# Optimization experiments

Measured on AMD Instinct MI355X. Metric: run time of the kernel, lower is better.

## Reference

```python
import jax
import jax.numpy as jnp
from jax import lax
import numpy as np

D_MODEL = 1024
BATCH = 4
SEQ = 4096
DEPTH = 2
DEC_BATCH = 16
DEC_SEQ = 64
PAST_LEN = 2048

CHUNK = 64
N_META = 16
RMS_EPS = 1e-6
N_HEADS = 8
HEAD_DIM = 64
ATTN_WIDTH = N_HEADS * HEAD_DIM
ROT_DIM = HEAD_DIM // 4
ROPE_THETA = 500000.0
IDX_HEADS = 4
IDX_DIM = 64
TOPK_MAX = 256
QBLOCK = 128
PAD_CHUNK = 2 ** 30
LRU_WIDTH = 512
LRU_BLOCKS = 8
LRU_BLOCK_DIM = LRU_WIDTH // LRU_BLOCKS
CONV_WIDTH = 4
LRU_C = 8.0
POOL_WIDTH = 512
POOL_WINDOWS = (2, 4, 8, 16)
POOL_GROUPS = 4
POOL_GROUP_DIM = POOL_WIDTH // POOL_GROUPS
POOL_HIST = 15
N_BRANCH = 3
BRANCH_WIDTH = 512
COL_SIZES = (ATTN_WIDTH, ATTN_WIDTH, ATTN_WIDTH, ATTN_WIDTH, IDX_HEADS * IDX_DIM, IDX_DIM, IDX_HEADS,
             LRU_WIDTH, LRU_WIDTH, POOL_WIDTH, POOL_WIDTH, N_BRANCH * D_MODEL)
N_IN = 4 * ATTN_WIDTH + IDX_HEADS * IDX_DIM + IDX_DIM + IDX_HEADS + 2 * LRU_WIDTH + 2 * POOL_WIDTH + N_BRANCH * D_MODEL


def rmsnorm(x, g):
    xf = x.astype(jnp.float32)
    y = xf * lax.rsqrt(jnp.mean(xf * xf, axis=-1, keepdims=True) + RMS_EPS) * g.astype(jnp.float32)
    return y.astype(x.dtype)


def rope(x, pos):
    half = ROT_DIM // 2
    inv = ROPE_THETA ** (-jnp.arange(0, ROT_DIM, 2, dtype=jnp.float32) / ROT_DIM)
    ang = pos.astype(jnp.float32)[:, None] * inv[None, :]
    cos = jnp.cos(ang)[None, :, None, :]
    sin = jnp.sin(ang)[None, :, None, :]
    xf = x.astype(jnp.float32)
    x1 = xf[..., :half]
    x2 = xf[..., half:ROT_DIM]
    out = jnp.concatenate([x1 * cos - x2 * sin, x2 * cos + x1 * sin, xf[..., ROT_DIM:]], axis=-1)
    return out.astype(x.dtype)


def sparse_attention(q, k, v, qi, ki, wi, q_chunk, k_chunk, topk):
    B, T = q.shape[0], q.shape[1]
    blk = min(QBLOCK, T)
    nb = -(-T // blk)
    pad = nb * blk - T

    def to_blocks(a):
        a = jnp.pad(a, [(0, 0), (0, pad)] + [(0, 0)] * (a.ndim - 2))
        return jnp.moveaxis(a.reshape((B, nb, blk) + a.shape[2:]), 1, 0)

    qc = jnp.pad(q_chunk, (0, pad), constant_values=PAD_CHUNK).reshape(nb, blk)
    scale = HEAD_DIM ** -0.5

    def block(args):
        qb, qib, wib, qcb = args
        s_idx = jax.nn.relu(jnp.einsum('bthd,bsd->bths', qib, ki))
        score = jnp.einsum('bth,bths->bts', wib, s_idx).astype(jnp.float32)
        ok = k_chunk[None, :] <= qcb[:, None]
        score = jnp.where(ok[None], score, -jnp.inf)
        top_val, top_idx = lax.top_k(score, topk)
        valid = jnp.isfinite(top_val)
        kg = jax.vmap(lambda kk, ii: kk[ii])(k, top_idx)
        vg = jax.vmap(lambda vv, ii: vv[ii])(v, top_idx)
        logits = jnp.einsum('bthd,btjhd->bthj', qb, kg).astype(jnp.float32) * scale
        logits = jnp.where(valid[:, :, None, :], logits, -jnp.inf)
        p = jax.nn.softmax(logits, axis=-1).astype(v.dtype)
        return jnp.einsum('bthj,btjhd->bthd', p, vg)

    out = lax.map(block, (to_blocks(q), to_blocks(qi), to_blocks(wi), qc))
    out = jnp.moveaxis(out, 0, 1).reshape((B, nb * blk) + out.shape[3:])
    return out[:, :T]


def rglru(xb, conv_st, h0, conv_w, conv_b, wa, ba, wx, bx, lam):
    B, T, W = xb.shape
    xp = jnp.concatenate([conv_st.astype(xb.dtype), xb], axis=1)
    xc = conv_b + xp[:, 0:T] * conv_w[0]
    for j in range(1, CONV_WIDTH):
        xc = xc + xp[:, j:j + T] * conv_w[j]
    xblk = xc.reshape(B, T, LRU_BLOCKS, LRU_BLOCK_DIM)
    r = jax.nn.sigmoid(jnp.einsum('btnc,ncd->btnd', xblk, wa).reshape(B, T, W) + ba)
    i = jax.nn.sigmoid(jnp.einsum('btnc,ncd->btnd', xblk, wx).reshape(B, T, W) + bx)
    log_a = -LRU_C * r.astype(jnp.float32) * jax.nn.softplus(-lam.astype(jnp.float32))
    a = jnp.exp(log_a)
    b = jnp.sqrt(-jnp.expm1(2.0 * log_a)) * (i * xc).astype(jnp.float32)
    b = b.at[:, 0].add(a[:, 0] * h0.astype(jnp.float32))

    def combine(e1, e2):
        a1, b1 = e1
        a2, b2 = e2
        return a1 * a2, a2 * b1 + b2

    _, h = lax.associative_scan(combine, (a, b), axis=1)
    return h.astype(xb.dtype), xp[:, -(CONV_WIDTH - 1):], h[:, -1].astype(xb.dtype)


def pool_mix(xc, pool_st, n_hist, pool_w, pool_scale):
    B, T, W = xc.shape
    xp = jnp.concatenate([pool_st.astype(xc.dtype), xc], axis=1).astype(jnp.float32)
    cs = jnp.concatenate([jnp.zeros((B, 1, W), jnp.float32), jnp.cumsum(xp, axis=1)], axis=1)
    t = jnp.arange(T)
    outs = []
    for g, w in enumerate(POOL_WINDOWS):
        sl = slice(g * POOL_GROUP_DIM, (g + 1) * POOL_GROUP_DIM)
        upper = cs[:, POOL_HIST + 1:POOL_HIST + 1 + T, sl]
        lower = cs[:, POOL_HIST + 1 - w:POOL_HIST + 1 - w + T, sl]
        cnt = jnp.minimum(w, t + 1 + n_hist).astype(jnp.float32)[None, :, None]
        outs.append((upper - lower) / cnt)
    pooled = jnp.concatenate(outs, axis=-1) - xp[:, POOL_HIST:]
    mixed = jnp.einsum('btgc,gcd->btgd', pooled.reshape(B, T, POOL_GROUPS, POOL_GROUP_DIM),
                       pool_w.astype(jnp.float32)).reshape(B, T, W) * pool_scale.astype(jnp.float32)
    return mixed.astype(xc.dtype), xp[:, -POOL_HIST:].astype(xc.dtype)


def mixer_layer(x, pos, q_chunk, k_chunk, topk, n_hist, k_past, v_past, ki_past, conv_st, lru_st, pool_st,
                norm_g, w_in, conv_w, conv_b, lru_wa, lru_ba, lru_wx, lru_bx, lru_lambda, pool_w, pool_scale,
                w_branch_out, w_out):
    B, T, _ = x.shape
    hn = rmsnorm(x, norm_g)
    proj = jnp.einsum('btd,dn->btn', hn, w_in)
    splits = np.cumsum(COL_SIZES)[:-1].tolist()
    q, k, v, ga, qi, ki, wi, xb, gb, xc, gc, gm = jnp.split(proj, splits, axis=-1)
    q = rope(q.reshape(B, T, N_HEADS, HEAD_DIM), pos)
    k = rope(k.reshape(B, T, N_HEADS, HEAD_DIM), pos)
    v = v.reshape(B, T, N_HEADS, HEAD_DIM)
    qi = rope(qi.reshape(B, T, IDX_HEADS, IDX_DIM), pos)
    ki = rope(ki[:, :, None, :], pos)[:, :, 0]
    k_all = jnp.concatenate([k_past.astype(k.dtype), k], axis=1)
    v_all = jnp.concatenate([v_past.astype(v.dtype), v], axis=1)
    ki_all = jnp.concatenate([ki_past.astype(ki.dtype), ki], axis=1)
    attn = sparse_attention(q, k_all, v_all, qi, ki_all, wi, q_chunk, k_chunk, topk).reshape(B, T, ATTN_WIDTH)
    y_a = attn * jax.nn.silu(ga)
    hb, conv_new, lru_new = rglru(xb, conv_st, lru_st, conv_w, conv_b, lru_wa, lru_ba, lru_wx, lru_bx, lru_lambda)
    y_b = hb * jax.nn.silu(gb)
    hc, pool_new = pool_mix(xc, pool_st, n_hist, pool_w, pool_scale)
    y_c = hc * jax.nn.silu(gc)
    branches = jnp.stack([y_a, y_b, y_c], axis=2)
    proj_b = jnp.einsum('btnc,ncd->btnd', branches, w_branch_out)
    gates = jax.nn.sigmoid(gm.reshape(B, T, N_BRANCH, D_MODEL))
    merged = jnp.sum(gates * proj_b, axis=2)
    out = x + jnp.einsum('btd,de->bte', merged, w_out)
    return out, (k, v, ki, conv_new, lru_new, pool_new)


def run_trunk(x, pos, q_chunk, k_chunk, topk, n_hist, k_past, v_past, ki_past, conv_st, lru_st, pool_st,
              norm_g, w_in, conv_w, conv_b, lru_wa, lru_ba, lru_wx, lru_bx, lru_lambda, pool_w, pool_scale,
              w_branch_out, w_out, final_norm_g):
    news = [[], [], [], [], [], []]
    for l in range(DEPTH):
        x, new = mixer_layer(x, pos, q_chunk, k_chunk, topk, n_hist, k_past[l], v_past[l], ki_past[l],
                             conv_st[l], lru_st[l], pool_st[l], norm_g[l], w_in[l], conv_w[l], conv_b[l],
                             lru_wa[l], lru_ba[l], lru_wx[l], lru_bx[l], lru_lambda[l], pool_w[l],
                             pool_scale[l], w_branch_out[l], w_out[l])
        for lst, arr in zip(news, new):
            lst.append(arr)
    y = rmsnorm(x, final_norm_g)
    k_n, v_n, ki_n, conv_n, lru_n, pool_n = [jnp.stack(lst) for lst in news]
    return y, k_n, v_n, ki_n, conv_n, lru_n, pool_n


def setup_inputs(seed: int = 0) -> dict:
    key = jax.random.key(seed)
    ks = jax.random.split(key, 24)
    f32 = jnp.float32
    nrm = lambda k, shape, s: jax.random.normal(k, shape, f32) * s
    u = jax.random.uniform(ks[16], (DEPTH, LRU_WIDTH), f32, minval=0.9, maxval=0.999)
    a0 = u ** (1.0 / LRU_C)
    lru_lambda = jnp.log(a0) - jnp.log1p(-a0)
    return {
        'x_prompt': nrm(ks[0], (BATCH, SEQ, D_MODEL), 1.0),
        'x_sample': nrm(ks[1], (DEC_BATCH, DEC_SEQ, D_MODEL), 1.0),
        'cache_k': nrm(ks[2], (DEPTH, DEC_BATCH, PAST_LEN, N_HEADS, HEAD_DIM), 1.0),
        'cache_v': nrm(ks[3], (DEPTH, DEC_BATCH, PAST_LEN, N_HEADS, HEAD_DIM), 1.0),
        'cache_kidx': nrm(ks[4], (DEPTH, DEC_BATCH, PAST_LEN, IDX_DIM), 1.0),
        'state_conv': nrm(ks[5], (DEPTH, DEC_BATCH, CONV_WIDTH - 1, LRU_WIDTH), 1.0),
        'state_lru': nrm(ks[6], (DEPTH, DEC_BATCH, LRU_WIDTH), 0.5),
        'state_pool': nrm(ks[7], (DEPTH, DEC_BATCH, POOL_HIST, POOL_WIDTH), 1.0),
        'meta_tokens': nrm(ks[8], (N_META, D_MODEL), 1.0),
        'norm_g': 1.0 + nrm(ks[9], (DEPTH, D_MODEL), 0.02),
        'w_in': nrm(ks[10], (DEPTH, D_MODEL, N_IN), D_MODEL ** -0.5),
        'conv_w': nrm(ks[11], (DEPTH, CONV_WIDTH, LRU_WIDTH), CONV_WIDTH ** -0.5),
        'conv_b': nrm(ks[12], (DEPTH, LRU_WIDTH), 0.01),
        'lru_wa': nrm(ks[13], (DEPTH, LRU_BLOCKS, LRU_BLOCK_DIM, LRU_BLOCK_DIM), LRU_BLOCK_DIM ** -0.5),
        'lru_ba': nrm(ks[14], (DEPTH, LRU_WIDTH), 0.01),
        'lru_wx': nrm(ks[15], (DEPTH, LRU_BLOCKS, LRU_BLOCK_DIM, LRU_BLOCK_DIM), LRU_BLOCK_DIM ** -0.5),
        'lru_bx': nrm(ks[17], (DEPTH, LRU_WIDTH), 0.01),
        'lru_lambda': lru_lambda,
        'pool_w': nrm(ks[18], (DEPTH, POOL_GROUPS, POOL_GROUP_DIM, POOL_GROUP_DIM), POOL_GROUP_DIM ** -0.5),
        'pool_scale': 1.0 + nrm(ks[19], (DEPTH, POOL_WIDTH), 0.02),
        'w_branch_out': nrm(ks[20], (DEPTH, N_BRANCH, BRANCH_WIDTH, D_MODEL), BRANCH_WIDTH ** -0.5),
        'w_out': nrm(ks[21], (DEPTH, D_MODEL, D_MODEL), D_MODEL ** -0.5),
        'final_norm_g': 1.0 + nrm(ks[22], (D_MODEL,), 0.02),
    }


def reference(x_prompt, x_sample, cache_k, cache_v, cache_kidx, state_conv, state_lru, state_pool,
              meta_tokens, norm_g, w_in, conv_w, conv_b, lru_wa, lru_ba, lru_wx, lru_bx, lru_lambda,
              pool_w, pool_scale, w_branch_out, w_out, final_norm_g):
    weights = (norm_g, w_in, conv_w, conv_b, lru_wa, lru_ba, lru_wx, lru_bx, lru_lambda, pool_w, pool_scale,
               w_branch_out, w_out, final_norm_g)
# ... rest of the reference not shown
```

## Files before the change

kernel.hip:

```cpp
#include <hip/hip_runtime.h>
#include <hip/hip_cooperative_groups.h>
#include <stdint.h>
#include <cstdio>
namespace cg = cooperative_groups;
#ifndef PROBE
#define PROBE 0
#endif

typedef unsigned short bfr;
typedef __attribute__((ext_vector_type(8))) short bf16x8;
typedef __attribute__((ext_vector_type(4))) float f32x4;
typedef __attribute__((ext_vector_type(2))) float f32x2;
typedef __attribute__((ext_vector_type(2))) __bf16 bf2_t;
#define DI __device__ __forceinline__
#define MFMA16(a, b, c) __builtin_amdgcn_mfma_f32_16x16x32_bf16((a), (b), (c), 0, 0, 0)

constexpr int DM = 1024;
constexpr int NB_P = 4, T_P = 4112, SEQ_P = 4096, NMETA = 16;
constexpr int NB_S = 16, T_S = 64, PAST = 2048, S_S = 2112;
constexpr int ROWS_P = NB_P * T_P;
constexpr int ROWS = ROWS_P + NB_S * T_S;
constexpr int MPAD = 17536;
constexpr int NIN = 7492, NPAD = 7552;
constexpr int KP_PAD = 4128;
// ... 42 lines not shown
constexpr size_t W_KBP = al256(W_GM + (size_t)MPAD * 3072 * 2);
constexpr size_t W_VTP = al256(W_KBP + (size_t)NB_P * KP_PAD * 512 * 2);
constexpr size_t W_KIBP = al256(W_VTP + (size_t)NB_P * 512 * KP_PAD * 2);
constexpr size_t W_KBS = al256(W_KIBP + (size_t)NB_P * KP_PAD * 64 * 2);
constexpr size_t W_VTS = al256(W_KBS + (size_t)NB_S * S_S * 512 * 2);
constexpr size_t W_KIBS = al256(W_VTS + (size_t)NB_S * 512 * S_S * 2);
constexpr size_t W_MASK = al256(W_KIBS + (size_t)NB_S * S_S * 64 * 2);
constexpr size_t W_AGG = al256(W_MASK + (size_t)ROWS * MW * 4);
constexpr size_t W_KMAX = al256(W_AGG + (size_t)NB_P * NTILE_P * 512 * 2 * 4);
constexpr size_t W_END = al256(W_KMAX + 1024);

struct Params {
  const float *x_prompt, *x_sample, *cache_k, *cache_v, *cache_kidx, *state_conv, *state_lru, *state_pool, *meta,
      *norm_g, *w_in, *conv_w, *conv_b, *lru_wa, *lru_ba, *lru_wx, *lru_bx, *lru_lambda, *pool_w, *pool_scale,
      *w_branch_out, *w_out, *final_g;
  float* out;
  char* ws;
};

extern __shared__ __attribute__((aligned(128))) char smem[];
__shared__ int sh_item;
__shared__ int sh_xinfo[4];

DI bfr f2bf(float x) {
  unsigned u = __float_as_uint(x);
  u += 0x7fffu + ((u >> 16) & 1u);
  return (bfr)(u >> 16);
}
DI float bf2f(bfr b) { return __uint_as_float(((unsigned)b) << 16); }
DI unsigned pack2(float a, float b) {
  f32x2 v = {a, b};
  bf2_t r = __builtin_convertvector(v, bf2_t);
  return __builtin_bit_cast(unsigned, r);
}
DI float sigm(float x) { return 1.f / (1.f + __expf(-x)); }
DI float silu(float x) { return x / (1.f + __expf(-x)); }
DI int get_tid() {
  int t = threadIdx.x;
  asm volatile("" : "+v"(t));
  return t;
}
DI unsigned sortable(float f) {
  unsigned u = __float_as_uint(f);
  return (u & 0x80000000u) ? ~u : (u | 0x80000000u);
}
DI void decode_row(int row, int& isP, int& sq, int& t) {
  if (row < ROWS_P) { isP = 1; sq = row / T_P; t = row - sq * T_P; }
  else { isP = 0; int r = row - ROWS_P; sq = r >> 6; t = r & 63; }
}

DI void tc_tile(const float* src, long sld, bfr* dst, long dld, int k0, int n0, float* tile, int mapmode) {
  const int tid = get_tid();
#pragma unroll 4
  for (int i = 0; i < 16; ++i) {
    int kk = i * 4 + (tid >> 6), nn = tid & 63;
    int n = n0 + nn, sn = n;
    if (mapmode) sn = n < 2368 ? n : (n < 7488 ? n + 4 : (n < 7492 ? 2368 + (n - 7488) : -1));
    tile[kk * 65 + nn] = sn >= 0 ? src[(long)(k0 + kk) * sld + sn] : 0.f;
  }
  __syncthreads();
#pragma unroll 4
  for (int i = 0; i < 16; ++i) {
    int nn = i * 4 + (tid >> 6), kk = tid & 63;
    dst[(long)(n0 + nn) * dld + k0 + kk] = f2bf(tile[kk * 65 + nn]);
  }
  __syncthreads();
}

DI void convert_cache(const Params& p, int layer, char*) {
  const int tid = get_tid();
  bfr* kbs = (bfr*)(p.ws + W_KBS);
  bfr* vts = (bfr*)(p.ws + W_VTS);
  bfr* kibs = (bfr*)(p.ws + W_KIBS);
  for (int it = blockIdx.x; it < NB_S * 32 * 8; it += gridDim.x) {
    int sb = it >> 8, r = it & 255, kt = r >> 3, nt = r & 7;
    tc_tile(p.cache_v + ((long)(layer * NB_S + sb) * PAST) * 512, 512, vts + (long)sb * 512 * S_S, S_S, kt * 64, nt * 64,
            (float*)smem, 0);
  }
  {
    const float4* src = (const float4*)(p.cache_k + (long)layer * NB_S * PAST * 512);
    const long n4 = (long)NB_S * PAST * 512 / 4;
    for (long i = (long)blockIdx.x * 256 + tid; i < n4; i += (long)gridDim.x * 256) {
      float4 v = src[i];
      long e = i * 4;
      int sb = (int)(e / ((long)PAST * 512));
      long rem = e - (long)sb * PAST * 512;
      uint2 o; o.x = pack2(v.x, v.y); o.y = pack2(v.z, v.w);
      *(uint2*)(kbs + (long)sb * S_S * 512 + rem) = o;
    }
  }
  {
    const float4* src = (const float4*)(p.cache_kidx + (long)layer * NB_S * PAST * 64);
    const long n4 = (long)NB_S * PAST * 64 / 4;
    for (long i = (long)blockIdx.x * 256 + tid; i < n4; i += (long)gridDim.x * 256) {
      float4 v = src[i];
      long e = i * 4;
      int sb = (int)(e / ((long)PAST * 64));
      long rem = e - (long)sb * PAST * 64;
      uint2 o; o.x = pack2(v.x, v.y); o.y = pack2(v.z, v.w);
      *(uint2*)(kibs + (long)sb * S_S * 64 + rem) = o;
    }
  }
}

DI void norm_phase(const Params& p, int mode) {
  const int tid = get_tid(), wid = __builtin_amdgcn_readfirstlane(tid >> 6), lane = tid & 63;
  float* xres = (float*)(p.ws + W_XRES);
  bfr* hn = (bfr*)(p.ws + W_HN);
  const float* g = mode == 0 ? p.norm_g : (mode == 1 ? p.norm_g + 1024 : p.final_g);
  for (int row = blockIdx.x * 4 + wid; row < ROWS; row += gridDim.x * 4) {
    int isP, sq, t;
    decode_row(row, isP, sq, t);
    const float* src;
    if (mode == 0) {
      if (isP) src = t < NMETA ? p.meta + (long)t * 1024 : p.x_prompt + ((long)sq * SEQ_P + t - NMETA) * 1024;
      else src = p.x_sample + (long)(row - ROWS_P) * 1024;
    } else src = xres + (long)row * 1024;
    float4 v[4];
    float ss = 0.f;
#pragma unroll
    for (int i = 0; i < 4; ++i) {
      v[i] = ((const float4*)src)[lane + i * 64];
      ss += v[i].x * v[i].x + v[i].y * v[i].y + v[i].z * v[i].z + v[i].w * v[i].w;
// ... 103 lines not shown
          : "v"(arow + sw0 + bo), "v"(brw + sw0 + bo), "v"(arow + sw1 + bo), "v"(brw + sw1 + bo)
          : "memory");
    } else {
      asm volatile(
          "ds_read_b128 %0, %12\n\tds_read_b128 %1, %12 offset:2048\n\tds_read_b128 %2, %12 offset:4096\n\tds_read_b128 %3, %12 offset:6144\n\t"
          "ds_read_b128 %4, %13\n\tds_read_b128 %5, %13 offset:2048\n\t"
          "ds_read_b128 %6, %14\n\tds_read_b128 %7, %14 offset:2048\n\tds_read_b128 %8, %14 offset:4096\n\tds_read_b128 %9, %14 offset:6144\n\t"
          "ds_read_b128 %10, %15\n\tds_read_b128 %11, %15 offset:2048\n\t"
          "s_waitcnt lgkmcnt(0)"
          : "=&v"(af[0][0]), "=&v"(af[0][1]), "=&v"(af[0][2]), "=&v"(af[0][3]), "=&v"(bfg[0][0]), "=&v"(bfg[0][1]),
            "=&v"(af[1][0]), "=&v"(af[1][1]), "=&v"(af[1][2]), "=&v"(af[1][3]), "=&v"(bfg[1][0]), "=&v"(bfg[1][1])
          : "v"(arow + sw0 + bo), "v"(brw + sw0 + bo), "v"(arow + sw1 + bo), "v"(brw + sw1 + bo)
          : "memory");
    }
#pragma unroll
    for (int ks = 0; ks < 2; ++ks)
#pragma unroll
      for (int m = 0; m < 4; ++m)
#pragma unroll
        for (int n = 0; n < NF; ++n) acc[m][n] = MFMA16(af[ks][m], bfg[ks][n], acc[m][n]);
  }
}

template <int REG>
DI void epi_region(const Params& p, int layer, f32x4 (&acc)[4][4], int rbase0, int rel, int fr, int fq) {
  const float2* rt = (const float2*)(p.ws + W_ROPE);
  constexpr bool doRope = (REG == 0 || REG == 1 || REG == 4 || REG == 5);
#pragma unroll
  for (int m = 0; m < 4; ++m) {
    const int rbase = rbase0 + m * 16 + fq * 4;
    const bool rowsValid = rbase < ROWS;
    int isP, sq, t0;
    decode_row(rowsValid ? rbase : 0, isP, sq, t0);
    if (doRope) {
      const int pos0 = isP ? t0 : PAST + t0;
#pragma unroll
      for (int j = 0; j < 4; ++j) {
        float v = acc[m][0][j];
        float pv = __shfl_xor(v, 8);
        float2 cs = rt[(pos0 + j) * 8 + (fr & 7)];
        acc[m][0][j] = (fr < 8) ? (v * cs.x - pv * cs.y) : (v * cs.x + pv * cs.y);
      }
    }
    if (rowsValid) {
#pragma unroll
      for (int n = 0; n < 4; ++n) {
        const int col = rel + n * 16 + fr;
        if (REG == 2) {
          uint2 pk; pk.x = pack2(acc[m][n][0], acc[m][n][1]); pk.y = pack2(acc[m][n][2], acc[m][n][3]);
          if (isP) *(uint2*)((bfr*)(p.ws + W_VTP) + ((long)sq * 512 + col) * KP_PAD + t0) = pk;
          else *(uint2*)((bfr*)(p.ws + W_VTS) + ((long)sq * 512 + col) * S_S + PAST + t0) = pk;
        }
#pragma unroll
        for (int j = 0; j < 4; ++j) {
          const float v = acc[m][n][j];
          const int row = rbase + j, t = t0 + j;
          if (REG == 0) ((bfr*)(p.ws + W_QB))[(long)row * 512 + col] = f2bf(v);
          if (REG == 1) {
            if (isP) { p.out[O_KP + ((long)(layer * NB_P + sq) * T_P + t) * 512 + col] = v; ((bfr*)(p.ws + W_KBP))[((long)sq * KP_PAD + t) * 512 + col] = f2bf(v); }
            else { p.out[O_KS + ((long)(layer * NB_S + sq) * T_S + t) * 512 + col] = v; ((bfr*)(p.ws + W_KBS))[((long)sq * S_S + PAST + t) * 512 + col] = f2bf(v); }
          }
          if (REG == 2) {
            if (isP) p.out[O_VP + ((long)(layer * NB_P + sq) * T_P + t) * 512 + col] = v;
            else p.out[O_VS + ((long)(layer * NB_S + sq) * T_S + t) * 512 + col] = v;
          }
          if (REG == 3) ((bfr*)(p.ws + W_GA))[(long)row * 512 + col] = f2bf(silu(v));
          if (REG == 4) ((bfr*)(p.ws + W_QIB))[(long)row * 256 + col] = f2bf(v);
          if (REG == 5) {
            if (isP) { p.out[O_KIP + ((long)(layer * NB_P + sq) * T_P + t) * 64 + col] = v; ((bfr*)(p.ws + W_KIBP))[((long)sq * KP_PAD + t) * 64 + col] = f2bf(v); }
            else { p.out[O_KIS + ((long)(layer * NB_S + sq) * T_S + t) * 64 + col] = v; ((bfr*)(p.ws + W_KIBS))[((long)sq * S_S + PAST + t) * 64 + col] = f2bf(v); }
          }
          if (REG == 6) {
            ((bfr*)(p.ws + W_XBB))[(long)row * 512 + col] = f2bf(v);
            if (isP) { if (t >= T_P - 3) p.out[O_CONVP + ((long)(layer * NB_P + sq) * 3 + (t - (T_P - 3))) * 512 + col] = v; }
            else { if (t >= T_S - 3) p.out[O_CONVS + ((long)(layer * NB_S + sq) * 3 + (t - (T_S - 3))) * 512 + col] = v; }
          }
          if (REG == 7) ((bfr*)(p.ws + W_GB))[(long)row * 512 + col] = f2bf(silu(v));
          if (REG == 8) {
            ((bfr*)(p.ws + W_XCB))[(long)row * 512 + col] = f2bf(v);
            if (isP) { if (t >= T_P - 15) p.out[O_POOLP + ((long)(layer * NB_P + sq) * 15 + (t - (T_P - 15))) * 512 + col] = v; }
            else { if (t >= T_S - 15) p.out[O_POOLS + ((long)(layer * NB_S + sq) * 15 + (t - (T_S - 15))) * 512 + col] = v; }
          }
          if (REG == 9) ((bfr*)(p.ws + W_GC))[(long)row * 512 + col] = f2bf(silu(v));
          if (REG == 10) ((bfr*)(p.ws + W_GM))[(long)row * 3072 + col] = f2bf(sigm(v));
          if (REG == 11) { if (col < 4) ((float*)(p.ws + W_WIB))[(long)row * 4 + col] = v; }
        }
      }
    }
  }
}

DI void epi_inproj(const Params& p, int layer, f32x4 (&acc)[4][4], int brow, int bcol) {
  const int tid = get_tid(), wid = __builtin_amdgcn_readfirstlane(tid >> 6), lane = tid & 63, wr = wid >> 1, wc = wid & 1, fr = lane & 15, fq = lane >> 4;
  const int c0 = bcol + wc * 64;
  const int rb = brow + wr * 64;
  if (c0 < C_K) epi_region<0>(p, layer, acc, rb, c0 - C_Q, fr, fq);
  else if (c0 < C_V) epi_region<1>(p, layer, acc, rb, c0 - C_K, fr, fq);
  else if (c0 < C_GA) epi_region<2>(p, layer, acc, rb, c0 - C_V, fr, fq);
  else if (c0 < C_QI) epi_region<3>(p, layer, acc, rb, c0 - C_GA, fr, fq);
  else if (c0 < C_KI) epi_region<4>(p, layer, acc, rb, c0 - C_QI, fr, fq);
  else if (c0 < C_XB) epi_region<5>(p, layer, acc, rb, c0 - C_KI, fr, fq);
  else if (c0 < C_GB) epi_region<6>(p, layer, acc, rb, c0 - C_XB, fr, fq);
  else if (c0 < C_XC) epi_region<7>(p, layer, acc, rb, c0 - C_GB, fr, fq);
  else if (c0 < C_GC) epi_region<8>(p, layer, acc, rb, c0 - C_XC, fr, fq);
  else if (c0 < C_GM) epi_region<9>(p, layer, acc, rb, c0 - C_GC, fr, fq);
  else if (c0 < C_WI) epi_region<10>(p, layer, acc, rb, c0 - C_GM, fr, fq);
  else epi_region<11>(p, layer, acc, rb, c0 - C_WI, fr, fq);
}

DI void phase_inproj(const Params& p, int layer, char*) {
  const bfr* A = (const bfr*)(p.ws + W_HN);
  const bfr* Bt = (const bfr*)(p.ws + W_WINT) + (long)layer * NPAD * 1024;
  constexpr int NTM = MPAD / 128, NTN = NPAD / 128;
  const int rank = sh_xinfo[0], nloc = sh_xinfo[1], ia = sh_xinfo[2], na = sh_xinfo[3];
  const int nbase = NTN / na, nrem = NTN % na;
  const int nn = nbase + (ia < nrem ? 1 : 0), n0 = ia * nbase + min(ia, nrem);
#if PROBE == 1
#pragma unroll 1
  for (int rep = 0; rep < 2; ++rep)
#endif
  for (int i = rank; i < NTM * nn; i += nloc) {
    const int tm = i / nn, tn = n0 + (i - tm * nn);
    f32x4 acc[4][4];
#pragma unroll
    for (int m = 0; m < 4; ++m)
#pragma unroll
      for (int n = 0; n < 4; ++n) acc[m][n] = f32x4{0.f, 0.f, 0.f, 0.f};
    gemm128<4>(A, 1024, Bt, 1024, 1024, tm * 128, tn * 128, smem, acc);
    epi_inproj(p, layer, acc, tm * 128, tn * 128);
  }
}

DI void phase_merge(const Params& p, int layer, char*) {
  const int tid = get_tid(), wid = __builtin_amdgcn_readfirstlane(tid >> 6), lane = tid & 63, wr = wid >> 1, wc = wid & 1, fr = lane & 15, fq = lane >> 4;
  const bfr* gmb = (const bfr*)(p.ws + W_GM);
  bfr* merged = (bfr*)(p.ws + W_HN);
  constexpr int NTM = MPAD / 128, NTN = 16;
  for (int tile = blockIdx.x; tile < NTM * NTN; tile += gridDim.x) {
    int tn = tile / NTM, tm = tile % NTM;
    const int brow = tm * 128, bcol = tn * 64;
    f32x4 tot[4][2];
#pragma unroll
    for (int m = 0; m < 4; ++m)
#pragma unroll
      for (int n = 0; n < 2; ++n) tot[m][n] = f32x4{0.f, 0.f, 0.f, 0.f};
#pragma unroll 1
    for (int br = 0; br < 3; ++br) {
      const bfr* A = (const bfr*)(p.ws + (br == 0 ? W_GA : (br == 1 ? W_GB : W_GC)));
      const bfr* Bt = (const bfr*)(p.ws + W_WBT) + (long)(layer * 3 + br) * 1024 * 512;
      f32x4 acc[4][2];
#pragma unroll
      for (int m = 0; m < 4; ++m)
#pragma unroll
        for (int n = 0; n < 2; ++n) acc[m][n] = f32x4{0.f, 0.f, 0.f, 0.f};
      gemm128<2>(A, 512, Bt, 512, 512, brow, bcol, smem, acc);
#pragma unroll
      for (int m = 0; m < 4; ++m)
#pragma unroll
        for (int j = 0; j < 4; ++j) {
          int row = brow + wr * 64 + m * 16 + fq * 4 + j;
          if (row < ROWS) {
#pragma unroll
            for (int n = 0; n < 2; ++n) {
              int col = bcol + wc * 32 + n * 16 + fr;
              float g = bf2f(gmb[(long)row * 3072 + br * 1024 + col]);
              tot[m][n][j] += g * acc[m][n][j];
            }
          }
        }
    }
#pragma unroll
    for (int m = 0; m < 4; ++m)
#pragma unroll
      for (int j = 0; j < 4; ++j) {
        int row = brow + wr * 64 + m * 16 + fq * 4 + j;
        if (row < ROWS) {
#pragma unroll
          for (int n = 0; n < 2; ++n) merged[(long)row * 1024 + bcol + wc * 32 + n * 16 + fr] = f2bf(tot[m][n][j]);
        }
      }
  }
}

DI void phase_out(const Params& p, int layer, char*) {
  const int tid = get_tid(), wid = __builtin_amdgcn_readfirstlane(tid >> 6), lane = tid & 63, wr = wid >> 1, wc = wid & 1, fr = lane & 15, fq = lane >> 4;
  const bfr* A = (const bfr*)(p.ws + W_HN);
  const bfr* Bt = (const bfr*)(p.ws + W_WOT) + (long)layer * 1024 * 1024;
  float* xres = (float*)(p.ws + W_XRES);
  constexpr int NTM = MPAD / 128, NTN = 8;
  for (int tile = blockIdx.x; tile < NTM * NTN; tile += gridDim.x) {
    int tn = tile / NTM, tm = tile % NTM;
    const int brow = tm * 128, bcol = tn * 128;
    f32x4 acc[4][4];
#pragma unroll
    for (int m = 0; m < 4; ++m)
#pragma unroll
      for (int n = 0; n < 4; ++n) acc[m][n] = f32x4{0.f, 0.f, 0.f, 0.f};
    gemm128<4>(A, 1024, Bt, 1024, 1024, brow, bcol, smem, acc);
#pragma unroll
    for (int m = 0; m < 4; ++m)
#pragma unroll
      for (int j = 0; j < 4; ++j) {
        int row = brow + wr * 64 + m * 16 + fq * 4 + j;
// ... 161 lines not shown
        const unsigned long long bal = __ballot(sel);
        if (lane == 0) *(uint2*)(mrowp + r * 2) = make_uint2((unsigned)bal, (unsigned)(bal >> 32));
      }
    }
  }
}

DI void lru_tile(const Params& p, int layer, int isP, int sq, int tile, int nb, int pass, char*) {
  const int tid = get_tid(), wid = __builtin_amdgcn_readfirstlane(tid >> 6), lane = tid & 63, fr = lane & 15, fq = lane >> 4;
  float* xbs = (float*)smem;
  float* as_ = xbs;
  float* xcs = xbs + 67 * 64;
  float* bs_ = xcs + 64 * 64;
  float* ab = bs_ + 64 * 64;
  bfr* xca = (bfr*)(ab + 512);
  const int T = isP ? T_P : T_S;
  const int rowbase = isP ? sq * T_P : ROWS_P + sq * 64;
  const int t0 = tile * 64, ch0 = nb * 64;
  const bfr* xbb = (const bfr*)(p.ws + W_XBB);
  bfr* gby = (bfr*)(p.ws + W_GB);
  float* agg = (float*)(p.ws + W_AGG);
  {
    const int c = tid & 63;
    for (int rr = tid >> 6; rr < 67; rr += 4) {
      int tt = t0 - 3 + rr;
      float v = 0.f;
      if (tt < 0) { if (!isP) v = p.state_conv[((long)(layer * NB_S + sq) * 3 + (3 + tt)) * 512 + ch0 + c]; }
      else if (tt < T) v = bf2f(xbb[(long)(rowbase + tt) * 512 + ch0 + c]);
      xbs[rr * 64 + c] = v;
    }
  }
  __syncthreads();
  {
    const int c = tid & 63;
    const float cb = p.conv_b[layer * 512 + ch0 + c];
    const float w0 = p.conv_w[(layer * 4 + 0) * 512 + ch0 + c], w1 = p.conv_w[(layer * 4 + 1) * 512 + ch0 + c],
                w2 = p.conv_w[(layer * 4 + 2) * 512 + ch0 + c], w3 = p.conv_w[(layer * 4 + 3) * 512 + ch0 + c];
    for (int t = tid >> 6; t < 64; t += 4) {
      float xc = cb + w0 * xbs[t * 64 + c] + w1 * xbs[(t + 1) * 64 + c] + w2 * xbs[(t + 2) * 64 + c] + w3 * xbs[(t + 3) * 64 + c];
      xcs[t * 64 + c] = xc;
      xca[t * 72 + c] = f2bf(xc);
    }
  }
  __syncthreads();
  {
    const bfr* WaT = (const bfr*)(p.ws + W_WAT) + (long)(layer * 8 + nb) * 4096;
    const bfr* WxT = (const bfr*)(p.ws + W_WXT) + (long)(layer * 8 + nb) * 4096;
    bf16x8 af0 = *(const bf16x8*)(xca + (wid * 16 + fr) * 72 + fq * 8);
    bf16x8 af1 = *(const bf16x8*)(xca + (wid * 16 + fr) * 72 + 32 + fq * 8);
#pragma unroll
    for (int nt = 0; nt < 4; ++nt) {
      const int d = nt * 16 + fr;
      bf16x8 ba0 = *(const bf16x8*)(WaT + d * 64 + fq * 8), ba1 = *(const bf16x8*)(WaT + d * 64 + 32 + fq * 8);
// ... 18 lines not shown
  }
  __syncthreads();
  const int c = tid & 63;
  {
    float A = 1.f, B = 0.f;
#pragma unroll
    for (int tt = 0; tt < 16; ++tt) {
      float a = as_[(wid * 16 + tt) * 64 + c], b = bs_[(wid * 16 + tt) * 64 + c];
      A *= a; B = a * B + b;
    }
    ab[(wid * 64 + c) * 2] = A;
    ab[(wid * 64 + c) * 2 + 1] = B;
  }
  __syncthreads();
  if (pass == 0) {
    if (wid == 0) {
      float A = 1.f, B = 0.f;
#pragma unroll
      for (int w = 0; w < 4; ++w) { float a = ab[(w * 64 + c) * 2], b = ab[(w * 64 + c) * 2 + 1]; A *= a; B = a * B + b; }
      *(float2*)(agg + ((long)(sq * NTILE_P + tile) * 512 + ch0 + c) * 2) = make_float2(A, B);
    }
  } else {
    float h = isP ? 0.f : p.state_lru[(long)(layer * NB_S + sq) * 512 + ch0 + c];
    for (int i = 0; i < tile; ++i) {
      float2 e = *(const float2*)(agg + ((long)(sq * NTILE_P + i) * 512 + ch0 + c) * 2);
      h = e.x * h + e.y;
    }
    for (int w = 0; w < wid; ++w) h = ab[(w * 64 + c) * 2] * h + ab[(w * 64 + c) * 2 + 1];
#pragma unroll
    for (int tt = 0; tt < 16; ++tt) {
      const int t = wid * 16 + tt;
      h = as_[t * 64 + c] * h + bs_[t * 64 + c];
      if (t0 + t < T) {
        const long idx = (long)(rowbase + t0 + t) * 512 + ch0 + c;
        gby[idx] = f2bf(h * bf2f(gby[idx]));
        if (t0 + t == T - 1) {
          if (isP) p.out[O_LRUP + (long)(layer * NB_P + sq) * 512 + ch0 + c] = h;
          else p.out[O_LRUS + (long)(layer * NB_S + sq) * 512 + ch0 + c] = h;
        }
      }
    }
  }
}

DI void pool_item(const Params& p, int layer, int isP, int sq, int tile, int g, char*) {
  const int tid = get_tid(), wid = __builtin_amdgcn_readfirstlane(tid >> 6), lane = tid & 63, fr = lane & 15, fq = lane >> 4;
  float* xps = (float*)smem;
  bfr* pa = (bfr*)(xps + 79 * 128);
  const int T = isP ? T_P : T_S;
  const int rowbase = isP ? sq * T_P : ROWS_P + sq * 64;
  const int t0 = tile * 64, ch0 = g * 128;
  const bfr* xcb = (const bfr*)(p.ws + W_XCB);
  bfr* gcy = (bfr*)(p.ws + W_GC);
  {
    const int c = tid & 127;
    for (int rr = tid >> 7; rr < 79; rr += 2) {
      int tt = t0 - 15 + rr;
      float v = 0.f;
      if (tt < 0) { if (!isP) v = p.state_pool[((long)(layer * NB_S + sq) * 15 + (15 + tt)) * 512 + ch0 + c]; }
      else if (tt < T) v = bf2f(xcb[(long)(rowbase + tt) * 512 + ch0 + c]);
      xps[rr * 128 + c] = v;
    }
  }
  __syncthreads();
  {
    const int c = tid & 127;
    const int w = 2 << g;
    const int nh = isP ? 0 : PAST;
    for (int t = tid >> 7; t < 64; t += 2) {
      float s = 0.f;
      for (int i = 0; i < w; ++i) s += xps[(15 + t - i) * 128 + c];
      int cnt = min(w, t0 + t + 1 + nh);
      float v = s / (float)cnt - xps[(15 + t) * 128 + c];
      pa[t * 136 + c] = f2bf(v);
    }
  }
  __syncthreads();
  {
    const bfr* PwT = (const bfr*)(p.ws + W_PWT) + (long)(layer * 4 + g) * 16384;
    bf16x8 af[4];
#pragma unroll
    for (int ks = 0; ks < 4; ++ks) af[ks] = *(const bf16x8*)(pa + (wid * 16 + fr) * 136 + ks * 32 + fq * 8);
#pragma unroll
    for (int nt = 0; nt < 8; ++nt) {
// ... 563 lines not shown
```

Before: 3.430 ms.

## Stage GEMM epilogues through LDS, widen branch-out tiles, batch global loads

Several unrelated changes land together. The in-projection epilogue now writes bf16 outputs into a per-wave LDS image and then stores coalesced 16-byte rows to global memory instead of scattered 2-byte stores. The branch-out GEMM tile grows from 64 to 128 columns, and its running gated sum is kept as packed bf16 rather than fp32. Several load loops (cache conversion, conv, pool, LRU prefix, transpose tile) are unrolled to issue many loads before use, and sigmoid/silu/f2bf switch to hardware rcp and packed conversion. The packed-bf16 accumulation across branches and the approximate reciprocal add rounding error, and the larger tile and register arrays raise register pressure.

After: 3.118 ms. 1.1x faster.

```diff
diff --git a/kernel.hip b/kernel.hip
--- a/kernel.hip
+++ b/kernel.hip
@@ -88,19 +88,15 @@
 __shared__ int sh_item;
 __shared__ int sh_xinfo[4];
 
-DI bfr f2bf(float x) {
-  unsigned u = __float_as_uint(x);
-  u += 0x7fffu + ((u >> 16) & 1u);
-  return (bfr)(u >> 16);
-}
 DI float bf2f(bfr b) { return __uint_as_float(((unsigned)b) << 16); }
 DI unsigned pack2(float a, float b) {
   f32x2 v = {a, b};
   bf2_t r = __builtin_convertvector(v, bf2_t);
   return __builtin_bit_cast(unsigned, r);
 }
-DI float sigm(float x) { return 1.f / (1.f + __expf(-x)); }
-DI float silu(float x) { return x / (1.f + __expf(-x)); }
+DI bfr f2bf(float x) { return (bfr)(pack2(x, 0.f) & 0xFFFFu); }
+DI float sigm(float x) { return __builtin_amdgcn_rcpf(1.f + __expf(-x)); }
+DI float silu(float x) { return x * __builtin_amdgcn_rcpf(1.f + __expf(-x)); }
 DI int get_tid() {
   int t = threadIdx.x;
   asm volatile("" : "+v"(t));
@@ -117,18 +113,19 @@
 
 DI void tc_tile(const float* src, long sld, bfr* dst, long dld, int k0, int n0, float* tile, int mapmode) {
   const int tid = get_tid();
-#pragma unroll 4
+  const int nn = tid & 63, kk0 = tid >> 6;
+  int n = n0 + nn, sn = n;
+  if (mapmode) sn = n < 2368 ? n : (n < 7488 ? n + 4 : (n < 7492 ? 2368 + (n - 7488) : -1));
+  float v[16];
+#pragma unroll
+  for (int i = 0; i < 16; ++i) v[i] = sn >= 0 ? src[(long)(k0 + i * 4 + kk0) * sld + sn] : 0.f;
+#pragma unroll
+  for (int i = 0; i < 16; ++i) tile[(i * 4 + kk0) * 65 + nn] = v[i];
+  __syncthreads();
+#pragma unroll
   for (int i = 0; i < 16; ++i) {
-    int kk = i * 4 + (tid >> 6), nn = tid & 63;
-    int n = n0 + nn, sn = n;
-    if (mapmode) sn = n < 2368 ? n : (n < 7488 ? n + 4 : (n < 7492 ? 2368 + (n - 7488) : -1));
-    tile[kk * 65 + nn] = sn >= 0 ? src[(long)(k0 + kk) * sld + sn] : 0.f;
-  }
-  __syncthreads();
-#pragma unroll 4
-  for (int i = 0; i < 16; ++i) {
-    int nn = i * 4 + (tid >> 6), kk = tid & 63;
-    dst[(long)(n0 + nn) * dld + k0 + kk] = f2bf(tile[kk * 65 + nn]);
+    int nn2 = i * 4 + (tid >> 6), kk = tid & 63;
+    dst[(long)(n0 + nn2) * dld + k0 + kk] = f2bf(tile[kk * 65 + nn2]);
   }
   __syncthreads();
 }
@@ -146,25 +143,43 @@
   {
     const float4* src = (const float4*)(p.cache_k + (long)layer * NB_S * PAST * 512);
     const long n4 = (long)NB_S * PAST * 512 / 4;
-    for (long i = (long)blockIdx.x * 256 + tid; i < n4; i += (long)gridDim.x * 256) {
-      float4 v = src[i];
-      long e = i * 4;
-      int sb = (int)(e / ((long)PAST * 512));
-      long rem = e - (long)sb * PAST * 512;
-      uint2 o; o.x = pack2(v.x, v.y); o.y = pack2(v.z, v.w);
-      *(uint2*)(kbs + (long)sb * S_S * 512 + rem) = o;
+    const long stride = (long)gridDim.x * 256;
+    for (long i = (long)blockIdx.x * 256 + tid; i < n4; i += 4 * stride) {
+      float4 v[4];
+#pragma unroll
+      for (int u = 0; u < 4; ++u) { const long ii = i + u * stride; v[u] = ii < n4 ? src[ii] : make_float4(0.f, 0.f, 0.f, 0.f); }
+#pragma unroll
+      for (int u = 0; u < 4; ++u) {
+        const long ii = i + u * stride;
+        if (ii < n4) {
+          const long e = ii * 4;
+          const int sb = (int)(e / ((long)PAST * 512));
+          const long rem = e - (long)sb * PAST * 512;
+          uint2 o; o.x = pack2(v[u].x, v[u].y); o.y = pack2(v[u].z, v[u].w);
+          *(uint2*)(kbs + (long)sb * S_S * 512 + rem) = o;
+        }
+      }
     }
   }
   {
     const float4* src = (const float4*)(p.cache_kidx + (long)layer * NB_S * PAST * 64);
     const long n4 = (long)NB_S * PAST * 64 / 4;
-    for (long i = (long)blockIdx.x * 256 + tid; i < n4; i += (long)gridDim.x * 256) {
-      float4 v = src[i];
-      long e = i * 4;
-      int sb = (int)(e / ((long)PAST * 64));
-      long rem = e - (long)sb * PAST * 64;
-      uint2 o; o.x = pack2(v.x, v.y); o.y = pack2(v.z, v.w);
-      *(uint2*)(kibs + (long)sb * S_S * 64 + rem) = o;
+    const long stride = (long)gridDim.x * 256;
+    for (long i = (long)blockIdx.x * 256 + tid; i < n4; i += 4 * stride) {
+      float4 v[4];
+#pragma unroll
+      for (int u = 0; u < 4; ++u) { const long ii = i + u * stride; v[u] = ii < n4 ? src[ii] : make_float4(0.f, 0.f, 0.f, 0.f); }
+#pragma unroll
+      for (int u = 0; u < 4; ++u) {
+        const long ii = i + u * stride;
+        if (ii < n4) {
+          const long e = ii * 4;
+          const int sb = (int)(e / ((long)PAST * 64));
+          const long rem = e - (long)sb * PAST * 64;
+          uint2 o; o.x = pack2(v[u].x, v[u].y); o.y = pack2(v[u].z, v[u].w);
+          *(uint2*)(kibs + (long)sb * S_S * 64 + rem) = o;
+        }
+      }
     }
   }
 }
@@ -314,10 +329,14 @@
   }
 }
 
+constexpr int EPI_PITCH = 72;
 template <int REG>
-DI void epi_region(const Params& p, int layer, f32x4 (&acc)[4][4], int rbase0, int rel, int fr, int fq) {
+DI void epi_region(const Params& p, int layer, f32x4 (&acc)[4][4], int rbase0, int rel, int lane, int wid) {
+  const int fr = lane & 15, fq = lane >> 4;
   const float2* rt = (const float2*)(p.ws + W_ROPE);
   constexpr bool doRope = (REG == 0 || REG == 1 || REG == 4 || REG == 5);
+  constexpr bool staged = (REG != 2 && REG != 11);
+  bfr* img = (bfr*)(smem + wid * (64 * EPI_PITCH * 2));
 #pragma unroll
   for (int m = 0; m < 4; ++m) {
     const int rbase = rbase0 + m * 16 + fq * 4;
@@ -334,70 +353,85 @@
         acc[m][0][j] = (fr < 8) ? (v * cs.x - pv * cs.y) : (v * cs.x + pv * cs.y);
       }
     }
-    if (rowsValid) {
-#pragma unroll
-      for (int n = 0; n < 4; ++n) {
-        const int col = rel + n * 16 + fr;
-        if (REG == 2) {
-          uint2 pk; pk.x = pack2(acc[m][n][0], acc[m][n][1]); pk.y = pack2(acc[m][n][2], acc[m][n][3]);
-          if (isP) *(uint2*)((bfr*)(p.ws + W_VTP) + ((long)sq * 512 + col) * KP_PAD + t0) = pk;
-          else *(uint2*)((bfr*)(p.ws + W_VTS) + ((long)sq * 512 + col) * S_S + PAST + t0) = pk;
-        }
-#pragma unroll
-        for (int j = 0; j < 4; ++j) {
-          const float v = acc[m][n][j];
-          const int row = rbase + j, t = t0 + j;
-          if (REG == 0) ((bfr*)(p.ws + W_QB))[(long)row * 512 + col] = f2bf(v);
-          if (REG == 1) {
-            if (isP) { p.out[O_KP + ((long)(layer * NB_P + sq) * T_P + t) * 512 + col] = v; ((bfr*)(p.ws + W_KBP))[((long)sq * KP_PAD + t) * 512 + col] = f2bf(v); }
-            else { p.out[O_KS + ((long)(layer * NB_S + sq) * T_S + t) * 512 + col] = v; ((bfr*)(p.ws + W_KBS))[((long)sq * S_S + PAST + t) * 512 + col] = f2bf(v); }
-          }
-          if (REG == 2) {
-            if (isP) p.out[O_VP + ((long)(layer * NB_P + sq) * T_P + t) * 512 + col] = v;
-            else p.out[O_VS + ((long)(layer * NB_S + sq) * T_S + t) * 512 + col] = v;
-          }
-          if (REG == 3) ((bfr*)(p.ws + W_GA))[(long)row * 512 + col] = f2bf(silu(v));
-          if (REG == 4) ((bfr*)(p.ws + W_QIB))[(long)row * 256 + col] = f2bf(v);
-          if (REG == 5) {
-            if (isP) { p.out[O_KIP + ((long)(layer * NB_P + sq) * T_P + t) * 64 + col] = v; ((bfr*)(p.ws + W_KIBP))[((long)sq * KP_PAD + t) * 64 + col] = f2bf(v); }
-            else { p.out[O_KIS + ((long)(layer * NB_S + sq) * T_S + t) * 64 + col] = v; ((bfr*)(p.ws + W_KIBS))[((long)sq * S_S + PAST + t) * 64 + col] = f2bf(v); }
-          }
+#pragma unroll
+    for (int n = 0; n < 4; ++n) {
+      const int col = rel + n * 16 + fr;
+      if (REG == 2 && rowsValid) {
+        uint2 pk; pk.x = pack2(acc[m][n][0], acc[m][n][1]); pk.y = pack2(acc[m][n][2], acc[m][n][3]);
+        if (isP) *(uint2*)((bfr*)(p.ws + W_VTP) + ((long)sq * 512 + col) * KP_PAD + t0) = pk;
+        else *(uint2*)((bfr*)(p.ws + W_VTS) + ((long)sq * 512 + col) * S_S + PAST + t0) = pk;
+      }
+#pragma unroll
+      for (int j = 0; j < 4; ++j) {
+        const float v = acc[m][n][j];
+        const int row = rbase + j, t = t0 + j;
+        if (rowsValid) {
+          if (REG == 1) { if (isP) p.out[O_KP + ((long)(layer * NB_P + sq) * T_P + t) * 512 + col] = v; else p.out[O_KS + ((long)(layer * NB_S + sq) * T_S + t) * 512 + col] = v; }
+          if (REG == 2) { if (isP) p.out[O_VP + ((long)(layer * NB_P + sq) * T_P + t) * 512 + col] = v; else p.out[O_VS + ((long)(layer * NB_S + sq) * T_S + t) * 512 + col] = v; }
+          if (REG == 5) { if (isP) p.out[O_KIP + ((long)(layer * NB_P + sq) * T_P + t) * 64 + col] = v; else p.out[O_KIS + ((long)(layer * NB_S + sq) * T_S + t) * 64 + col] = v; }
           if (REG == 6) {
-            ((bfr*)(p.ws + W_XBB))[(long)row * 512 + col] = f2bf(v);
             if (isP) { if (t >= T_P - 3) p.out[O_CONVP + ((long)(layer * NB_P + sq) * 3 + (t - (T_P - 3))) * 512 + col] = v; }
             else { if (t >= T_S - 3) p.out[O_CONVS + ((long)(layer * NB_S + sq) * 3 + (t - (T_S - 3))) * 512 + col] = v; }
           }
-          if (REG == 7) ((bfr*)(p.ws + W_GB))[(long)row * 512 + col] = f2bf(silu(v));
           if (REG == 8) {
-            ((bfr*)(p.ws + W_XCB))[(long)row * 512 + col] = f2bf(v);
             if (isP) { if (t >= T_P - 15) p.out[O_POOLP + ((long)(layer * NB_P + sq) * 15 + (t - (T_P - 15))) * 512 + col] = v; }
             else { if (t >= T_S - 15) p.out[O_POOLS + ((long)(layer * NB_S + sq) * 15 + (t - (T_S - 15))) * 512 + col] = v; }
           }
-          if (REG == 9) ((bfr*)(p.ws + W_GC))[(long)row * 512 + col] = f2bf(silu(v));
-          if (REG == 10) ((bfr*)(p.ws + W_GM))[(long)row * 3072 + col] = f2bf(sigm(v));
           if (REG == 11) { if (col < 4) ((float*)(p.ws + W_WIB))[(long)row * 4 + col] = v; }
         }
+        if (staged) {
+          float y = v;
+          if (REG == 3 || REG == 7 || REG == 9) y = silu(v);
+          if (REG == 10) y = sigm(v);
+          img[(m * 16 + fq * 4 + j) * EPI_PITCH + n * 16 + fr] = f2bf(y);
+        }
+      }
+    }
+  }
+  if (staged) {
+    asm volatile("s_waitcnt lgkmcnt(0)" ::: "memory");
+#pragma unroll
+    for (int it = 0; it < 8; ++it) {
+      const int r = it * 8 + (lane >> 3), ch = lane & 7;
+      const int row = rbase0 + r;
+      if (row < ROWS) {
+        int isP, sq, t;
+        decode_row(row, isP, sq, t);
+        bfr* dst;
+        if (REG == 0) dst = (bfr*)(p.ws + W_QB) + (long)row * 512;
+        else if (REG == 1) dst = isP ? (bfr*)(p.ws + W_KBP) + ((long)sq * KP_PAD + t) * 512 : (bfr*)(p.ws + W_KBS) + ((long)sq * S_S + PAST + t) * 512;
+        else if (REG == 3) dst = (bfr*)(p.ws + W_GA) + (long)row * 512;
+        else if (REG == 4) dst = (bfr*)(p.ws + W_QIB) + (long)row * 256;
+        else if (REG == 5) dst = isP ? (bfr*)(p.ws + W_KIBP) + ((long)sq * KP_PAD + t) * 64 : (bfr*)(p.ws + W_KIBS) + ((long)sq * S_S + PAST + t) * 64;
+        else if (REG == 6) dst = (bfr*)(p.ws + W_XBB) + (long)row * 512;
+        else if (REG == 7) dst = (bfr*)(p.ws + W_GB) + (long)row * 512;
+        else if (REG == 8) dst = (bfr*)(p.ws + W_XCB) + (long)row * 512;
+        else if (REG == 9) dst = (bfr*)(p.ws + W_GC) + (long)row * 512;
+        else dst = (bfr*)(p.ws + W_GM) + (long)row * 3072;
+        const uint4 val = *(const uint4*)(img + r * EPI_PITCH + ch * 8);
+        *(uint4*)(dst + rel + ch * 8) = val;
       }
     }
   }
 }
 
 DI void epi_inproj(const Params& p, int layer, f32x4 (&acc)[4][4], int brow, int bcol) {
-  const int tid = get_tid(), wid = __builtin_amdgcn_readfirstlane(tid >> 6), lane = tid & 63, wr = wid >> 1, wc = wid & 1, fr = lane & 15, fq = lane >> 4;
+  const int tid = get_tid(), wid = __builtin_amdgcn_readfirstlane(tid >> 6), lane = tid & 63, wr = wid >> 1, wc = wid & 1;
   const int c0 = bcol + wc * 64;
   const int rb = brow + wr * 64;
-  if (c0 < C_K) epi_region<0>(p, layer, acc, rb, c0 - C_Q, fr, fq);
-  else if (c0 < C_V) epi_region<1>(p, layer, acc, rb, c0 - C_K, fr, fq);
-  else if (c0 < C_GA) epi_region<2>(p, layer, acc, rb, c0 - C_V, fr, fq);
-  else if (c0 < C_QI) epi_region<3>(p, layer, acc, rb, c0 - C_GA, fr, fq);
-  else if (c0 < C_KI) epi_region<4>(p, layer, acc, rb, c0 - C_QI, fr, fq);
-  else if (c0 < C_XB) epi_region<5>(p, layer, acc, rb, c0 - C_KI, fr, fq);
-  else if (c0 < C_GB) epi_region<6>(p, layer, acc, rb, c0 - C_XB, fr, fq);
-  else if (c0 < C_XC) epi_region<7>(p, layer, acc, rb, c0 - C_GB, fr, fq);
-  else if (c0 < C_GC) epi_region<8>(p, layer, acc, rb, c0 - C_XC, fr, fq);
-  else if (c0 < C_GM) epi_region<9>(p, layer, acc, rb, c0 - C_GC, fr, fq);
-  else if (c0 < C_WI) epi_region<10>(p, layer, acc, rb, c0 - C_GM, fr, fq);
-  else epi_region<11>(p, layer, acc, rb, c0 - C_WI, fr, fq);
+  __syncthreads();
+  if (c0 < C_K) epi_region<0>(p, layer, acc, rb, c0 - C_Q, lane, wid);
+  else if (c0 < C_V) epi_region<1>(p, layer, acc, rb, c0 - C_K, lane, wid);
+  else if (c0 < C_GA) epi_region<2>(p, layer, acc, rb, c0 - C_V, lane, wid);
+  else if (c0 < C_QI) epi_region<3>(p, layer, acc, rb, c0 - C_GA, lane, wid);
+  else if (c0 < C_KI) epi_region<4>(p, layer, acc, rb, c0 - C_QI, lane, wid);
+  else if (c0 < C_XB) epi_region<5>(p, layer, acc, rb, c0 - C_KI, lane, wid);
+  else if (c0 < C_GB) epi_region<6>(p, layer, acc, rb, c0 - C_XB, lane, wid);
+  else if (c0 < C_XC) epi_region<7>(p, layer, acc, rb, c0 - C_GB, lane, wid);
+  else if (c0 < C_GC) epi_region<8>(p, layer, acc, rb, c0 - C_XC, lane, wid);
+  else if (c0 < C_GM) epi_region<9>(p, layer, acc, rb, c0 - C_GC, lane, wid);
+  else if (c0 < C_WI) epi_region<10>(p, layer, acc, rb, c0 - C_GM, lane, wid);
+  else epi_region<11>(p, layer, acc, rb, c0 - C_WI, lane, wid);
 }
 
 DI void phase_inproj(const Params& p, int layer, char*) {
@@ -427,50 +461,53 @@
   const int tid = get_tid(), wid = __builtin_amdgcn_readfirstlane(tid >> 6), lane = tid & 63, wr = wid >> 1, wc = wid & 1, fr = lane & 15, fq = lane >> 4;
   const bfr* gmb = (const bfr*)(p.ws + W_GM);
   bfr* merged = (bfr*)(p.ws + W_HN);
-  constexpr int NTM = MPAD / 128, NTN = 16;
+  constexpr int NTM = MPAD / 128, NTN = 8;
   for (int tile = blockIdx.x; tile < NTM * NTN; tile += gridDim.x) {
     int tn = tile / NTM, tm = tile % NTM;
-    const int brow = tm * 128, bcol = tn * 64;
-    f32x4 tot[4][2];
+    const int brow = tm * 128, bcol = tn * 128;
+    unsigned tot[4][4][2];
 #pragma unroll
     for (int m = 0; m < 4; ++m)
 #pragma unroll
-      for (int n = 0; n < 2; ++n) tot[m][n] = f32x4{0.f, 0.f, 0.f, 0.f};
+      for (int n = 0; n < 4; ++n) { tot[m][n][0] = 0u; tot[m][n][1] = 0u; }
 #pragma unroll 1
     for (int br = 0; br < 3; ++br) {
       const bfr* A = (const bfr*)(p.ws + (br == 0 ? W_GA : (br == 1 ? W_GB : W_GC)));
       const bfr* Bt = (const bfr*)(p.ws + W_WBT) + (long)(layer * 3 + br) * 1024 * 512;
-      f32x4 acc[4][2];
+      f32x4 acc[4][4];
 #pragma unroll
       for (int m = 0; m < 4; ++m)
 #pragma unroll
-        for (int n = 0; n < 2; ++n) acc[m][n] = f32x4{0.f, 0.f, 0.f, 0.f};
-      gemm128<2>(A, 512, Bt, 512, 512, brow, bcol, smem, acc);
-#pragma unroll
-      for (int m = 0; m < 4; ++m)
-#pragma unroll
-        for (int j = 0; j < 4; ++j) {
-          int row = brow + wr * 64 + m * 16 + fq * 4 + j;
-          if (row < ROWS) {
-#pragma unroll
-            for (int n = 0; n < 2; ++n) {
-              int col = bcol + wc * 32 + n * 16 + fr;
-              float g = bf2f(gmb[(long)row * 3072 + br * 1024 + col]);
-              tot[m][n][j] += g * acc[m][n][j];
-            }
+        for (int n = 0; n < 4; ++n) acc[m][n] = f32x4{0.f, 0.f, 0.f, 0.f};
+      gemm128<4>(A, 512, Bt, 512, 512, brow, bcol, smem, acc);
+#pragma unroll
+      for (int m = 0; m < 4; ++m) {
+        const int row0 = brow + wr * 64 + m * 16 + fq * 4;
+        if (row0 < ROWS) {
+#pragma unroll
+          for (int n = 0; n < 4; ++n) {
+            const int col = bcol + wc * 64 + n * 16 + fr;
+            const bfr* gp = gmb + (long)row0 * 3072 + br * 1024 + col;
+            const float g0 = bf2f(gp[0]), g1 = bf2f(gp[3072]), g2 = bf2f(gp[2 * 3072]), g3 = bf2f(gp[3 * 3072]);
+            const unsigned t0 = tot[m][n][0], t1 = tot[m][n][1];
+            tot[m][n][0] = pack2(__uint_as_float(t0 << 16) + g0 * acc[m][n][0], __uint_as_float(t0 & 0xFFFF0000u) + g1 * acc[m][n][1]);
+            tot[m][n][1] = pack2(__uint_as_float(t1 << 16) + g2 * acc[m][n][2], __uint_as_float(t1 & 0xFFFF0000u) + g3 * acc[m][n][3]);
           }
         }
-    }
-#pragma unroll
-    for (int m = 0; m < 4; ++m)
-#pragma unroll
-      for (int j = 0; j < 4; ++j) {
-        int row = brow + wr * 64 + m * 16 + fq * 4 + j;
-        if (row < ROWS) {
-#pragma unroll
-          for (int n = 0; n < 2; ++n) merged[(long)row * 1024 + bcol + wc * 32 + n * 16 + fr] = f2bf(tot[m][n][j]);
-        }
-      }
+      }
+    }
+#pragma unroll
+    for (int m = 0; m < 4; ++m) {
+      const int row0 = brow + wr * 64 + m * 16 + fq * 4;
+      if (row0 < ROWS) {
+#pragma unroll
+        for (int n = 0; n < 4; ++n) {
+          bfr* mp = merged + (long)row0 * 1024 + bcol + wc * 64 + n * 16 + fr;
+          mp[0] = (bfr)(tot[m][n][0] & 0xFFFFu); mp[1024] = (bfr)(tot[m][n][0] >> 16);
+          mp[2048] = (bfr)(tot[m][n][1] & 0xFFFFu); mp[3072] = (bfr)(tot[m][n][1] >> 16);
+        }
+      }
+    }
   }
 }
 
@@ -678,13 +715,20 @@
   float* agg = (float*)(p.ws + W_AGG);
   {
     const int c = tid & 63;
-    for (int rr = tid >> 6; rr < 67; rr += 4) {
-      int tt = t0 - 3 + rr;
+    float vv[17];
+#pragma unroll
+    for (int i = 0; i < 17; ++i) {
+      const int rr = i * 4 + (tid >> 6);
+      const int tt = t0 - 3 + rr;
       float v = 0.f;
-      if (tt < 0) { if (!isP) v = p.state_conv[((long)(layer * NB_S + sq) * 3 + (3 + tt)) * 512 + ch0 + c]; }
-      else if (tt < T) v = bf2f(xbb[(long)(rowbase + tt) * 512 + ch0 + c]);
-      xbs[rr * 64 + c] = v;
-    }
+      if (rr < 67) {
+        if (tt < 0) { if (!isP) v = p.state_conv[((long)(layer * NB_S + sq) * 3 + (3 + tt)) * 512 + ch0 + c]; }
+        else if (tt < T) v = bf2f(xbb[(long)(rowbase + tt) * 512 + ch0 + c]);
+      }
+      vv[i] = v;
+    }
+#pragma unroll
+    for (int i = 0; i < 17; ++i) { const int rr = i * 4 + (tid >> 6); if (rr < 67) xbs[rr * 64 + c] = vv[i]; }
   }
   __syncthreads();
   {
@@ -749,9 +793,13 @@
     }
   } else {
     float h = isP ? 0.f : p.state_lru[(long)(layer * NB_S + sq) * 512 + ch0 + c];
-    for (int i = 0; i < tile; ++i) {
-      float2 e = *(const float2*)(agg + ((long)(sq * NTILE_P + i) * 512 + ch0 + c) * 2);
-      h = e.x * h + e.y;
+    for (int i0 = 0; i0 < tile; i0 += 16) {
+      float2 e[16];
+#pragma unroll
+      for (int u = 0; u < 16; ++u)
+        e[u] = (i0 + u < tile) ? *(const float2*)(agg + ((long)(sq * NTILE_P + i0 + u) * 512 + ch0 + c) * 2) : make_float2(1.f, 0.f);
+#pragma unroll
+      for (int u = 0; u < 16; ++u) h = e[u].x * h + e[u].y;
     }
     for (int w = 0; w < wid; ++w) h = ab[(w * 64 + c) * 2] * h + ab[(w * 64 + c) * 2 + 1];
 #pragma unroll
@@ -781,12 +829,22 @@
   bfr* gcy = (bfr*)(p.ws + W_GC);
   {
     const int c = tid & 127;
-    for (int rr = tid >> 7; rr < 79; rr += 2) {
-      int tt = t0 - 15 + rr;
-      float v = 0.f;
-      if (tt < 0) { if (!isP) v = p.state_pool[((long)(layer * NB_S + sq) * 15 + (15 + tt)) * 512 + ch0 + c]; }
-      else if (tt < T) v = bf2f(xcb[(long)(rowbase + tt) * 512 + ch0 + c]);
-      xps[rr * 128 + c] = v;
+#pragma unroll
+    for (int b8 = 0; b8 < 5; ++b8) {
+      float vv[8];
+#pragma unroll
+      for (int u = 0; u < 8; ++u) {
+        const int rr = (b8 * 8 + u) * 2 + (tid >> 7);
+        const int tt = t0 - 15 + rr;
+        float v = 0.f;
+        if (rr < 79) {
+          if (tt < 0) { if (!isP) v = p.state_pool[((long)(layer * NB_S + sq) * 15 + (15 + tt)) * 512 + ch0 + c]; }
+          else if (tt < T) v = bf2f(xcb[(long)(rowbase + tt) * 512 + ch0 + c]);
+        }
+        vv[u] = v;
+      }
+#pragma unroll
+      for (int u = 0; u < 8; ++u) { const int rr = (b8 * 8 + u) * 2 + (tid >> 7); if (rr < 79) xps[rr * 128 + c] = vv[u]; }
     }
   }
   __syncthreads();
```
